# Optimization experiments

Hardware: AMD Instinct MI355X
Metric: run time of the kernel (lower is better)

Reference implementation:

```python
"""One layer of a bidirectional hybrid encoder (Hymba-style parallel head groups) applied to two request
batches with the same weights.

Layer (post-norm, DeepNorm residual scaling, alpha = (2*DEPTH)**0.25):
  p = x @ w_in, with columns split into [q | k | v | u | gate_b | gate_c]
  A: dilated sliding-window attention with mixed dilations (LongNet-style) and ALiBi.
     Configurations (window, dilation) = (128,1), (512,4), (2048,16). Each query attends to
     keys at offsets k*d, |k| <= window/(2d). The three results are combined with weights
     softmax(lse) over the three configurations.
  B: short gated convolution  y = gate_b * conv3_centred(gate_c * u)   (depthwise, width 3)
  mix = concat(rms(A)*g_attn, rms(B)*g_conv) @ w_o
  x = LN1(alpha*x + mix)
  x = LN2(alpha*x + SwiGLU(x))
Inputs : x_prompt (BATCH, SEQ, D_MODEL), x_sample (DEC_BATCH, DEC_SEQ, D_MODEL), weights.
Outputs: (y_prompt (BATCH, SEQ, D_MODEL), y_sample (DEC_BATCH, DEC_SEQ, D_MODEL)).
"""
import math
import jax, jax.numpy as jnp
from jax import lax
import numpy as np

D_MODEL = 1024
BATCH = 8
SEQ = 4096
DEPTH = 1
DEC_BATCH = 2
DEC_SEQ = 16384

ATTN_WIDTH = D_MODEL // 2
CONV_WIDTH = D_MODEL - ATTN_WIDTH
HEAD_DIM = 64
N_ATTN_HEADS = ATTN_WIDTH // HEAD_DIM
ATTN_CONFIGS = ((128, 1), (512, 4), (2048, 16))
BLK = 64
CONV_K = 3
D_FF = ((int(math.ceil(8 * D_MODEL / 3)) + 255) // 256) * 256
IN_WIDTH = 3 * ATTN_WIDTH + 3 * CONV_WIDTH
ALPHA = (2.0 * DEPTH) ** 0.25
BETA = (8.0 * DEPTH) ** -0.25
LN_EPS = 1e-5
NEG = -1e30


def _alibi_slopes():
    return jnp.asarray(np.array([2.0 ** (-8.0 * (h + 1) / N_ATTN_HEADS) for h in range(N_ATTN_HEADS)], dtype=np.float32))


def _layernorm(x, g, b):
    xf = x.astype(jnp.float32)
    mu = jnp.mean(xf, axis=-1, keepdims=True)
    var = jnp.mean(jnp.square(xf - mu), axis=-1, keepdims=True)
    y = (xf - mu) * lax.rsqrt(var + LN_EPS) * g.astype(jnp.float32) + b.astype(jnp.float32)
    return y.astype(x.dtype)


def _rmsnorm(x, g):
    xf = x.astype(jnp.float32)
    y = xf * lax.rsqrt(jnp.mean(jnp.square(xf), axis=-1, keepdims=True) + LN_EPS) * g.astype(jnp.float32)
    return y.astype(x.dtype)


def _dilated_band_attention(q, k, v, window, dilation, slopes):
    """q,k,v: (B,S,H,Dh). Keys gathered by stride: positions with the same residue mod dilation form a
    subsequence of length S/dilation, on which each query sees a centred band of +-window/(2*dilation) steps.
    Returns o (B,S,H,Dh) and lse (B,S,H) in float32."""
    B, S, H, Dh = q.shape
    d = dilation
    half = window // (2 * d)
    n = S // d
    nb = -(-n // BLK)
    n_pad = nb * BLK

    def to_sub(t):
        return t.reshape(B, n, d, H, Dh).transpose(0, 2, 1, 3, 4)

    qs = jnp.pad(to_sub(q), ((0, 0), (0, 0), (0, n_pad - n), (0, 0), (0, 0)))
    qs = qs.reshape(B, d, nb, BLK, H, Dh)
    pad_kv = ((0, 0), (0, 0), (BLK, n_pad - n + BLK), (0, 0), (0, 0))
    kp = jnp.pad(to_sub(k), pad_kv)
    vp = jnp.pad(to_sub(v), pad_kv)
    kb = jnp.concatenate([kp[:, :, o:o + n_pad].reshape(B, d, nb, BLK, H, Dh) for o in (0, BLK, 2 * BLK)], axis=3)
    vb = jnp.concatenate([vp[:, :, o:o + n_pad].reshape(B, d, nb, BLK, H, Dh) for o in (0, BLK, 2 * BLK)], axis=3)

    s = jnp.einsum('bdnqhc,bdnkhc->bdnhqk', qs, kb, preferred_element_type=jnp.float32) * (1.0 / math.sqrt(Dh))
    qi = jnp.arange(nb)[:, None] * BLK + jnp.arange(BLK)[None, :]
    kj = jnp.arange(nb)[:, None] * BLK - BLK + jnp.arange(3 * BLK)[None, :]
    rel = jnp.abs(qi[:, :, None] - kj[:, None, :])
    valid = ((kj >= 0) & (kj < n))[:, None, :] & (rel <= half)
    dist = (rel * d).astype(jnp.float32)
    bias = -slopes[None, :, None, None] * dist[:, None]
    s = jnp.where(valid[:, None], s + bias, NEG)
    m = jnp.max(s, axis=-1, keepdims=True)
    p = jnp.exp(s - m)
    den = jnp.sum(p, axis=-1, keepdims=True)
    lse = (m + jnp.log(den))[..., 0]
    o = jnp.einsum('bdnhqk,bdnkhc->bdnqhc', p / den, vb.astype(jnp.float32))
    o = o.reshape(B, d, n_pad, H, Dh)[:, :, :n].transpose(0, 2, 1, 3, 4).reshape(B, S, H, Dh)
    lse = lse.transpose(0, 1, 2, 4, 3).reshape(B, d, n_pad, H)[:, :, :n].transpose(0, 2, 1, 3).reshape(B, S, H)
    return o, lse


def _mixed_dilated_attention(q, k, v):
    slopes = _alibi_slopes()
    outs, lses = [], []
    for window, dilation in ATTN_CONFIGS:
        o, l = _dilated_band_attention(q, k, v, window, dilation, slopes)
        outs.append(o)
        lses.append(l)
    w = jax.nn.softmax(jnp.stack(lses, axis=-1), axis=-1)
    o = sum(outs[i] * w[..., i:i + 1] for i in range(len(ATTN_CONFIGS)))
    return o.astype(q.dtype)


def _short_conv(u, gate_b, gate_c, conv_w):
    """u, gates: (B,S,C); conv_w: (3,C) depthwise, centred, zero padded."""
    h = gate_c * u
    hp = jnp.pad(h, ((0, 0), (1, 1), (0, 0)))
    c = conv_w[0] * hp[:, :-2] + conv_w[1] * hp[:, 1:-1] + conv_w[2] * hp[:, 2:]
    return gate_b * c


def _layer(x, w_in, conv_w, g_attn, g_conv, w_o, ln1_g, ln1_b, w_gate, w_up, w_down, ln2_g, ln2_b):
    B, S, _ = x.shape
    p = x @ w_in
    A = ATTN_WIDTH
    C = CONV_WIDTH
    q = p[..., 0:A].reshape(B, S, N_ATTN_HEADS, HEAD_DIM)
    k = p[..., A:2 * A].reshape(B, S, N_ATTN_HEADS, HEAD_DIM)
    v = p[..., 2 * A:3 * A].reshape(B, S, N_ATTN_HEADS, HEAD_DIM)
    u = p[..., 3 * A:3 * A + C]
    gate_b = p[..., 3 * A + C:3 * A + 2 * C]
    gate_c = p[..., 3 * A + 2 * C:3 * A + 3 * C]
    attn = _mixed_dilated_attention(q, k, v).reshape(B, S, A)
    conv = _short_conv(u, gate_b, gate_c, conv_w)
    mix = jnp.concatenate([_rmsnorm(attn, g_attn), _rmsnorm(conv, g_conv)], axis=-1) @ w_o
    x = _layernorm(ALPHA * x + mix, ln1_g, ln1_b)
    ffn = (jax.nn.silu(x @ w_gate) * (x @ w_up)) @ w_down
    x = _layernorm(ALPHA * x + ffn, ln2_g, ln2_b)
    return x


def setup_inputs(seed: int = 0) -> dict:
    key = jax.random.key(seed)
    ks = jax.random.split(key, 16)
    f32 = jnp.float32
    nrm = lambda k, s: jax.random.normal(k, s, dtype=f32)
    return {
        "x_prompt": nrm(ks[0], (BATCH, SEQ, D_MODEL)),
        "x_sample": nrm(ks[1], (DEC_BATCH, DEC_SEQ, D_MODEL)),
        "w_in": nrm(ks[2], (D_MODEL, IN_WIDTH)) * D_MODEL ** -0.5,
        "conv_w": nrm(ks[3], (CONV_K, CONV_WIDTH)) * CONV_K ** -0.5,
        "g_attn": 1.0 + 0.02 * nrm(ks[4], (ATTN_WIDTH,)),
        "g_conv": 1.0 + 0.02 * nrm(ks[5], (CONV_WIDTH,)),
        "w_o": nrm(ks[6], (D_MODEL, D_MODEL)) * (D_MODEL ** -0.5) * BETA,
        "ln1_g": 1.0 + 0.02 * nrm(ks[7], (D_MODEL,)),
        "ln1_b": 0.02 * nrm(ks[8], (D_MODEL,)),
        "w_gate": nrm(ks[9], (D_MODEL, D_FF)) * D_MODEL ** -0.5,
        "w_up": nrm(ks[10], (D_MODEL, D_FF)) * D_MODEL ** -0.5,
        "w_down": nrm(ks[11], (D_FF, D_MODEL)) * (D_FF ** -0.5) * BETA,
        "ln2_g": 1.0 + 0.02 * nrm(ks[12], (D_MODEL,)),
        "ln2_b": 0.02 * nrm(ks[13], (D_MODEL,)),
    }


def reference(x_prompt, x_sample, w_in, conv_w, g_attn, g_conv, w_o, ln1_g, ln1_b, w_gate, w_up, w_down, ln2_g, ln2_b):
    y_prompt = x_prompt
    y_sample = x_sample
    for _ in range(DEPTH):
        y_prompt = _layer(y_prompt, w_in, conv_w, g_attn, g_conv, w_o, ln1_g, ln1_b, w_gate, w_up, w_down, ln2_g, ln2_b)
        y_sample = _layer(y_sample, w_in, conv_w, g_attn, g_conv, w_o, ln1_g, ln1_b, w_gate, w_up, w_down, ln2_g, ln2_b)
    return (y_prompt, y_sample)
```

## Files before the change

### kernel.hip

```cpp
#include <hip/hip_runtime.h>
#include <hip/hip_cooperative_groups.h>
#include <cstdio>
#include <cstdint>
#include <cmath>
namespace cg = cooperative_groups;
namespace pg8 {
#define PG8_LAS __attribute__((address_space(3)))
typedef unsigned short bf16_t;
typedef short bf16x8 __attribute__((ext_vector_type(8)));
typedef float f32x4 __attribute__((ext_vector_type(4)));
typedef unsigned u32x4 __attribute__((ext_vector_type(4)));
constexpr int BM = 256, BK = 64, HALF = 128, HTB = HALF * BK * 2  , STAGE_BYTES = 8 * HTB, NXCD = 8, WGM = 8;

__host__ __device__ __forceinline__ int lds_byte(int r, int c) { const int st = (r >> 4) * 2 + (c >> 5), rr = r & 15, cc = c & 31, ob = rr * 64 + cc * 2; return st * 1024 + (ob ^ (((ob >> 9) & 1) << 5)); }
__host__ __device__ __forceinline__ void stage_rc(int b, int& R, int& C) { const int st = b / 1024, sb = b % 1024, swz = sb ^ (((sb >> 9) & 1) << 5); R = (st >> 1) * 16 + swz / 64; C = (st & 1) * 32 + (swz % 64) / 2; }
__host__ __device__ __forceinline__ int perm32(int rho) { const int n = rho >> 4, i = rho & 15; return 8 * (i >> 2) + 4 * n + (i & 3); }

struct Unit { int pm, pn; };
struct Gemm { const bf16_t* A; const bf16_t* Bt; int M, N, K; };

struct StaticOrder {
    int nM, nN, nwg, G, c;
    __host__ __device__ void init(int M, int N, int G_, int c_) { nM = M / BM; nN = N / BM; nwg = nM * nN; G = G_; c = c_; }
    __host__ __device__ bool next(int i, Unit& u) const {
// ... 161 lines not shown
#pragma unroll
                for (int m = 0; m < 4; ++m)
#pragma unroll
                    for (int n = 0; n < 2; ++n) acc[a][b][m][n] = (f32x4){0.f, 0.f, 0.f, 0.f};
        cur = nxt; cA = nA; cB = nB; ++ui;
        if constexpr (ALIGN_EPI) { if (wr == 1) PG8_BAR; }
    }
    PG8_WAIT_V(0);
    if constexpr (!ALIGN_EPI) { if (wr == 0) PG8_BAR; }
    PG8_BAR;
    if constexpr (Epi::AFTER_DRAIN) { E.fused(acc, cur, wr, wc, fr, fq, lds, wid, lane); S.done(cur); }
#undef PG8_SA
#undef PG8_SB
#undef PG8_STAGE
#undef PG8_LDA
#undef PG8_LDB
#undef PG8_MMA
#undef PG8_WAIT_V
#undef PG8_WAIT_L
#undef PG8_BAR
#undef PG8_SCHED
}
}

constexpr int NWAVES = 8;
constexpr int DM = 1024, MTOT = 65536, MP = 32768, NIN = 3072, FF = 2816, NGU = 2 * FF;
constexpr float LN_EPS = 1e-5f, ALPHA = 1.189207115002721f  , LOG2E = 1.4426950408889634f;
constexpr size_t MiB = 1u << 20;
constexpr size_t WS_WIN = 1 * MiB, WS_WO = 7 * MiB, WS_WGU = 9 * MiB, WS_WD = 20 * MiB;
constexpr size_t WS_P = 32 * MiB;
constexpr size_t WS_Y1 = 160 * MiB;
constexpr size_t WS_X1B = 32 * MiB;
constexpr size_t WS_H = 160 * MiB;
constexpr size_t WS_END = 512 * MiB;
constexpr int RING_BYTES = 131072, XCH_OFF = RING_BYTES, LDS_BYTES = 147456;

#define GAS __attribute__((address_space(1)))
#define LAS __attribute__((address_space(3)))
typedef unsigned short bf16;
typedef unsigned v4u __attribute__((ext_vector_type(4)));
typedef unsigned v2u __attribute__((ext_vector_type(2)));
typedef float f32x4 __attribute__((ext_vector_type(4)));
typedef float f32x16 __attribute__((ext_vector_type(16)));
typedef short bf16x8 __attribute__((ext_vector_type(8)));
typedef short v4i16_t __attribute__((ext_vector_type(4)));
#define LDS_WAIT() asm volatile("s_waitcnt lgkmcnt(0)" ::: "memory")
__device__ __forceinline__ unsigned f2bf(float f) { unsigned u = __builtin_bit_cast(unsigned, f); return (u + 0x7fffu + ((u >> 16) & 1u)) >> 16; }
__device__ __forceinline__ unsigned pk2(float lo, float hi) { return f2bf(lo) | (f2bf(hi) << 16); }
__device__ __forceinline__ float bflo(unsigned w) { return __uint_as_float(w << 16); }
__device__ __forceinline__ float bfhi(unsigned w) { return __uint_as_float(w & 0xffff0000u); }
__device__ __forceinline__ float wave_sum(float v) {
#pragma unroll
    for (int o = 1; o < 64; o <<= 1) v += __shfl_xor(v, o);
    return v;
}

__device__ __forceinline__ void transpose_item(const float* W, int K, int N, bf16* WT, int mode, LAS float* scr, int item, int lane) {
    const int nblk = N / 32, kb = item / nblk, nb = item % nblk, k0 = 64 * kb, n0 = 32 * nb;
#pragma unroll 8
    for (int i = 0; i < 32; ++i) { const int kk = 2 * i + (lane >> 5); scr[kk * 33 + (lane & 31)] = W[(size_t)(k0 + kk) * N + n0 + (lane & 31)]; }
    LDS_WAIT(); asm volatile("" ::: "memory");
    const int rb = (mode == 0) ? n0 : (2 * (n0 & ~127) + (n0 & 127) + (mode == 2 ? 128 : 0));
    const int c = lane & 7;
#pragma unroll
    for (int j = 0; j < 4; ++j) { const int n = (lane >> 3) + 8 * j; const LAS float* s = scr + (8 * c) * 33 + n;
        v4u o; o.x = pk2(s[0 * 33], s[1 * 33]); o.y = pk2(s[2 * 33], s[3 * 33]); o.z = pk2(s[4 * 33], s[5 * 33]); o.w = pk2(s[6 * 33], s[7 * 33]);
        *(v4u*)(WT + (size_t)(rb + n) * K + k0 + 8 * c) = o; }
    LDS_WAIT(); asm volatile("" ::: "memory");
}

__device__ __forceinline__ void attn_task(const bf16* __restrict__ P, bf16* __restrict__ MIX, const float* __restrict__ g_attn, LAS unsigned char* lds,
                                          int row0, int r, int wave, int lane, int parity) {
    const int i = lane & 31, hi = lane >> 5, h = wave;
    const int S = row0 < MP ? 4096 : 16384;
    const int seq_lo = row0 & ~(S - 1), seq_hi = seq_lo + S;
    const int qtok = row0 + r + 16 * i;
    LAS unsigned char* wl = lds + wave * 16384;
    bf16x8 qf[4];
    { const bf16* qp = P + (size_t)qtok * NIN + h * 64 + hi * 8;
#pragma unroll
      for (int d0 = 0; d0 < 4; ++d0) qf[d0] = *(const bf16x8*)(qp + 16 * d0); }
    const float slope2 = __builtin_amdgcn_exp2f(-(float)(h + 1)) * LOG2E;
    const float cs = 0.125f * LOG2E;
    f32x16 o0, o1;
#pragma unroll
    for (int k = 0; k < 16; ++k) { o0[k] = 0.f; o1[k] = 0.f; }
    float mref = 0.f, l = 0.f;
    const int kkey = lane >> 3, kchA = (lane & 7) ^ (lane >> 4);
    const int vkey = (lane & 31) >> 2, vch = ((lane >> 5) & 1) * 4 + (lane & 3);
    const char* Pk = (const char*)P + (size_t)(512 + h * 64) * 2;
    const char* Pv = (const char*)P + (size_t)(1024 + h * 64) * 2 + vch * 16;
    const int tokb = row0 + r;
#define CH_PARAMS(c, D, dl0) int D, dl0; if ((c) < 5) { D = 16; dl0 = -1024 + 512 * (c); } else if ((c) < 13) { D = 4; dl0 = -256 + 128 * ((c) - 5); } else { D = 1; dl0 = -64 + 32 * ((c) - 13); }
#define ISSUE(c, b) do { CH_PARAMS(c, D_, dl_) const int t0_ = tokb + dl_; \
        _Pragma("unroll") for (int n = 0; n < 4; ++n) { int tk = t0_ + D_ * (8 * n + kkey); tk = tk < seq_lo ? seq_lo : (tk >= seq_hi ? seq_hi - 1 : tk); \
            __builtin_amdgcn_global_load_lds((const unsigned*)(Pk + (size_t)tk * (NIN * 2) + (((n & 1) ? (kchA ^ 4) : kchA) << 4)), (LAS unsigned*)(wl + (b) * 8192 + n * 1024), 16, 0, 0); } \
        _Pragma("unroll") for (int n = 0; n < 4; ++n) { int tv = t0_ + D_ * (8 * n + vkey); tv = tv < seq_lo ? seq_lo : (tv >= seq_hi ? seq_hi - 1 : tv); \
            __builtin_amdgcn_global_load_lds((const unsigned*)(Pv + (size_t)tv * (NIN * 2)), (LAS unsigned*)(wl + (b) * 8192 + 4096 + n * 1024), 16, 0, 0); } } while (0)
    LDS_WAIT();
    ISSUE(0, 0);
    const int koff = i * 128, ksw = (i >> 1) & 7;
    const int voff = (4 * hi + ((lane & 15) >> 2)) * 64 + ((lane >> 4) & 1) * 32 + (lane & 3) * 8;
    for (int c = 0; c < 33; ++c) {
        const int b = c & 1;
        LDS_WAIT();
        if (c + 1 < 33) { ISSUE(c + 1, b ^ 1); asm volatile("s_waitcnt vmcnt(8)" ::: "memory"); }
        else asm volatile("s_waitcnt vmcnt(0)" ::: "memory");
        const LAS unsigned char* kb = wl + b * 8192 + koff;
        f32x16 s;
#pragma unroll
        for (int k = 0; k < 16; ++k) s[k] = 0.f;
#pragma unroll
        for (int d0 = 0; d0 < 4; ++d0) { const bf16x8 kf = *(const LAS bf16x8*)(kb + (((2 * d0 + hi) ^ ksw) << 4)); s = __builtin_amdgcn_mfma_f32_32x32x16_bf16(kf, qf[d0], s, 0, 0, 0); }
        CH_PARAMS(c, D, dl0)
        const float Df = (float)D, Xf = (float)(16 * i - dl0 - 4 * D * hi);
        const float xlo = fmaxf(-64.f * Df, (float)(qtok - seq_hi + 1)), xhi = fminf(64.f * Df, (float)(qtok - seq_lo));
        float cmax = -INFINITY;
#pragma unroll
        for (int rr = 0; rr < 16; ++rr) { const float crr = (float)((rr & 3) + 8 * (rr >> 2));
            const float xf = fmaf(Df, -crr, Xf);
            float tv = fmaf(s[rr], cs, fmaf(fabsf(xf), -slope2, -mref));
            tv = (xf >= xlo && xf <= xhi) ? tv : -INFINITY;
            s[rr] = tv; cmax = fmaxf(cmax, tv); }
        cmax = fmaxf(cmax, __shfl_xor(cmax, 32));
        if (__any(cmax > 8.f)) {
            const float dl = cmax > 8.f ? cmax : 0.f; mref += dl;
            const float f = __builtin_amdgcn_exp2f(-dl); l *= f;
#pragma unroll
            for (int k = 0; k < 16; ++k) { s[k] -= dl; o0[k] *= f; o1[k] *= f; }
        }
        float ps = 0.f;
#pragma unroll
        for (int k = 0; k < 16; ++k) { s[k] = __builtin_amdgcn_exp2f(s[k]); ps += s[k]; }
        l += ps;
        v4u pw0, pw1;
        pw0.x = pg8::cvt_pk_bf16(s[0], s[1]); pw0.y = pg8::cvt_pk_bf16(s[2], s[3]); pw0.z = pg8::cvt_pk_bf16(s[4], s[5]); pw0.w = pg8::cvt_pk_bf16(s[6], s[7]);
        pw1.x = pg8::cvt_pk_bf16(s[8], s[9]); pw1.y = pg8::cvt_pk_bf16(s[10], s[11]); pw1.z = pg8::cvt_pk_bf16(s[12], s[13]); pw1.w = pg8::cvt_pk_bf16(s[14], s[15]);
        const bf16x8 pb0 = __builtin_bit_cast(bf16x8, pw0), pb1 = __builtin_bit_cast(bf16x8, pw1);
        const LAS unsigned char* vb = wl + b * 8192 + 4096 + voff;
#define VTR(off) __builtin_amdgcn_ds_read_tr16_b64_v4i16((LAS v4i16_t*)(vb + (off)))
#define VFR(st, d0) ({ const v4i16_t lo_ = VTR((4 * (st) + (d0)) * 512), hi_ = VTR((4 * (st) + (d0)) * 512 + 1024); (bf16x8){lo_[0], lo_[1], lo_[2], lo_[3], hi_[0], hi_[1], hi_[2], hi_[3]}; })
        { const bf16x8 v00 = VFR(0, 0), v01 = VFR(0, 1), v10 = VFR(1, 0), v11 = VFR(1, 1);
          o0 = __builtin_amdgcn_mfma_f32_32x32x16_bf16(v00, pb0, o0, 0, 0, 0); o1 = __builtin_amdgcn_mfma_f32_32x32x16_bf16(v01, pb0, o1, 0, 0, 0);
          o0 = __builtin_amdgcn_mfma_f32_32x32x16_bf16(v10, pb1, o0, 0, 0, 0); o1 = __builtin_amdgcn_mfma_f32_32x32x16_bf16(v11, pb1, o1, 0, 0, 0); }
#undef VFR
#undef VTR
    }
#undef ISSUE
#undef CH_PARAMS
    l += __shfl_xor(l, 32);
    const float inv = 1.0f / l;
    float ssq = 0.f;
#pragma unroll
    for (int k = 0; k < 16; ++k) { o0[k] *= inv; o1[k] *= inv; ssq += o0[k] * o0[k] + o1[k] * o1[k]; }
    ssq += __shfl_xor(ssq, 32);
    LAS float* xch = (LAS float*)(lds + XCH_OFF + parity * 1024);
    if (hi == 0) xch[h * 32 + i] = ssq;
    __syncthreads();
    float tot = 0.f;
#pragma unroll
    for (int hh = 0; hh < 8; ++hh) tot += xch[hh * 32 + i];
    const float rstd = 1.0f / sqrtf(tot * (1.0f / 512.0f) + LN_EPS);
    LAS unsigned char* stg = wl;
#pragma unroll
    for (int d0 = 0; d0 < 2; ++d0)
#pragma unroll
        for (int g4 = 0; g4 < 4; ++g4) { const f32x4 gv = *(const f32x4*)(g_attn + h * 64 + 32 * d0 + 8 * g4 + 4 * hi);
            float a0, a1, a2, a3;
            if (d0 == 0) { a0 = o0[4 * g4]; a1 = o0[4 * g4 + 1]; a2 = o0[4 * g4 + 2]; a3 = o0[4 * g4 + 3]; } else { a0 = o1[4 * g4]; a1 = o1[4 * g4 + 1]; a2 = o1[4 * g4 + 2]; a3 = o1[4 * g4 + 3]; }
            v2u w; w.x = pg8::cvt_pk_bf16(a0 * rstd * gv[0], a1 * rstd * gv[1]); w.y = pg8::cvt_pk_bf16(a2 * rstd * gv[2], a3 * rstd * gv[3]);
            *(LAS v2u*)(stg + i * 144 + (32 * d0 + 8 * g4 + 4 * hi) * 2) = w; }
    LDS_WAIT();
#pragma unroll
    for (int n = 0; n < 4; ++n) { const int row = 8 * n + (lane >> 3), ch = lane & 7; const v4u v = *(const LAS v4u*)(stg + row * 144 + ch * 16);
        *(v4u*)(MIX + (size_t)(row0 + r + 16 * row) * DM + h * 64 + ch * 8) = v; }
    LDS_WAIT();
}

__device__ __forceinline__ void conv_rows(const bf16* __restrict__ P, bf16* __restrict__ MIX, const float* __restrict__ conv_w, const float* __restrict__ g_conv, int t0, int lane) {
    const int S = t0 < MP ? 4096 : 16384;
    const int seq_lo = t0 & ~(S - 1), seq_hi = seq_lo + S;
    const int ch0 = 8 * lane;
    float w0[8], w1[8], w2[8], gc[8];
#pragma unroll
    for (int j = 0; j < 2; ++j) { const f32x4 a = *(const f32x4*)(conv_w + ch0 + 4 * j), b = *(const f32x4*)(conv_w + 512 + ch0 + 4 * j), c = *(const f32x4*)(conv_w + 1024 + ch0 + 4 * j), g = *(const f32x4*)(g_conv + ch0 + 4 * j);
#pragma unroll
        for (int k = 0; k < 4; ++k) { w0[4 * j + k] = a[k]; w1[4 * j + k] = b[k]; w2[4 * j + k] = c[k]; gc[4 * j + k] = g[k]; } }
    const bf16* Pu = P + 1536 + ch0; const bf16* Pgb = P + 2048 + ch0; const bf16* Pgc = P + 2560 + ch0;
#define HROW(dst, t) do { if ((t) >= seq_lo && (t) < seq_hi) { const v4u uu = *(const v4u*)(Pu + (size_t)(t) * NIN), cc = *(const v4u*)(Pgc + (size_t)(t) * NIN); \
        dst[0] = bflo(uu.x) * bflo(cc.x); dst[1] = bfhi(uu.x) * bfhi(cc.x); dst[2] = bflo(uu.y) * bflo(cc.y); dst[3] = bfhi(uu.y) * bfhi(cc.y); \
        dst[4] = bflo(uu.z) * bflo(cc.z); dst[5] = bfhi(uu.z) * bfhi(cc.z); dst[6] = bflo(uu.w) * bflo(cc.w); dst[7] = bfhi(uu.w) * bfhi(cc.w); } \
        else { _Pragma("unroll") for (int k_ = 0; k_ < 8; ++k_) dst[k_] = 0.f; } } while (0)
    float hp[8], hc[8], hn[8];
    HROW(hp, t0 - 1); HROW(hc, t0);
    for (int t = t0; t < t0 + 32; ++t) {
        HROW(hn, t + 1);
        const v4u bb = *(const v4u*)(Pgb + (size_t)t * NIN);
        float gb[8] = {bflo(bb.x), bfhi(bb.x), bflo(bb.y), bfhi(bb.y), bflo(bb.z), bfhi(bb.z), bflo(bb.w), bfhi(bb.w)};
        float y[8]; float ssq = 0.f;
#pragma unroll
        for (int k = 0; k < 8; ++k) { y[k] = gb[k] * (w0[k] * hp[k] + w1[k] * hc[k] + w2[k] * hn[k]); ssq += y[k] * y[k]; }
        ssq = wave_sum(ssq);
        const float rstd = 1.0f / sqrtf(ssq * (1.0f / 512.0f) + LN_EPS);
        v4u o; o.x = pk2(y[0] * rstd * gc[0], y[1] * rstd * gc[1]); o.y = pk2(y[2] * rstd * gc[2], y[3] * rstd * gc[3]); o.z = pk2(y[4] * rstd * gc[4], y[5] * rstd * gc[5]); o.w = pk2(y[6] * rstd * gc[6], y[7] * rstd * gc[7]);
        *(v4u*)(MIX + (size_t)t * DM + 512 + ch0) = o;
#pragma unroll
        for (int k = 0; k < 8; ++k) { hp[k] = hc[k]; hc[k] = hn[k]; }
    }
#undef HROW
}

template <bool TO_BF16> __device__ __forceinline__ void ln_rows(const float* Y, float* OF, bf16* OB, const float* __restrict__ g, const float* __restrict__ bta, int gw, int ngw, int lane) {
    f32x4 gv[4], bv[4];
#pragma unroll
    for (int j = 0; j < 4; ++j) { gv[j] = *((const f32x4*)g + lane + 64 * j); bv[j] = *((const f32x4*)bta + lane + 64 * j); }
    for (int m = gw; m < MTOT; m += ngw) {
        const f32x4* xr = (const f32x4*)(Y + (size_t)m * DM) + lane;
        f32x4 v[4]; float s = 0.f;
#pragma unroll
        for (int j = 0; j < 4; ++j) { v[j] = xr[64 * j]; s += (v[j][0] + v[j][1]) + (v[j][2] + v[j][3]); }
        const float mean = wave_sum(s) * (1.f / DM); float s2 = 0.f;
#pragma unroll
        for (int j = 0; j < 4; ++j) { v[j] = v[j] - mean; s2 += (v[j][0] * v[j][0] + v[j][1] * v[j][1]) + (v[j][2] * v[j][2] + v[j][3] * v[j][3]); }
        const float rstd = 1.f / sqrtf(wave_sum(s2) * (1.f / DM) + LN_EPS);
#pragma unroll
        for (int j = 0; j < 4; ++j) { const f32x4 o = v[j] * rstd * gv[j] + bv[j];
            if (TO_BF16) { v2u w; w.x = pk2(o[0], o[1]); w.y = pk2(o[2], o[3]); *((v2u*)(OB + (size_t)m * DM) + lane + 64 * j) = w; }
            else *((f32x4*)(OF + (size_t)m * DM) + lane + 64 * j) = o; }
    }
}

struct Args { const float* in[14]; float* out; unsigned char* ws; };
__global__ void __launch_bounds__(NWAVES * 64, 2) hymba_fwd(Args a) {
    extern __shared__ __attribute__((aligned(16))) unsigned char lds_raw[];
    cg::grid_group grid = cg::this_grid();
    LAS unsigned char* lds = (LAS unsigned char*)lds_raw;
    const int tid = threadIdx.x, lane = tid & 63, wave = __builtin_amdgcn_readfirstlane(tid >> 6);
    const int G = gridDim.x, bx = blockIdx.x;
    const int vcu = (G % 8 == 0) ? (bx % 8) * (G / 8) + bx / 8 : bx;
    const int gw = vcu * NWAVES + wave, NGW = G * NWAVES;
    const float *x_p = a.in[0], *x_s = a.in[1], *w_in = a.in[2], *conv_w = a.in[3], *g_attn = a.in[4], *g_conv = a.in[5], *w_o = a.in[6], *ln1_g = a.in[7], *ln1_b = a.in[8],
                *w_gate = a.in[9], *w_up = a.in[10], *w_down = a.in[11], *ln2_g = a.in[12], *ln2_b = a.in[13];
    unsigned char* ws = a.ws;
    bf16 *Win_t = (bf16*)(ws + WS_WIN), *Wo_t = (bf16*)(ws + WS_WO), *Wgu_t = (bf16*)(ws + WS_WGU), *Wd_t = (bf16*)(ws + WS_WD);
    bf16 *XB = (bf16*)a.out, *MIX = (bf16*)a.out, *Pb = (bf16*)(ws + WS_P), *X1B = (bf16*)(ws + WS_X1B), *HB = (bf16*)(ws + WS_H);
    float* Y1 = (float*)(ws + WS_Y1);

    {
        LAS float* scr = (LAS float*)(lds + wave * 16384);
        constexpr int I_IN = (DM / 64) * (NIN / 32), I_O = (DM / 64) * (DM / 32), I_G = (DM / 64) * (FF / 32), I_D = (FF / 64) * (DM / 32);
        constexpr int NITEMS = I_IN + I_O + 2 * I_G + I_D;
        for (int it = gw; it < NITEMS; it += NGW) {
            int r = it;
            if (r < I_IN) { transpose_item(w_in, DM, NIN, Win_t, 0, scr, r, lane); continue; } r -= I_IN;
            if (r < I_O) { transpose_item(w_o, DM, DM, Wo_t, 0, scr, r, lane); continue; } r -= I_O;
            if (r < I_G) { transpose_item(w_gate, DM, FF, Wgu_t, 1, scr, r, lane); continue; } r -= I_G;
            if (r < I_G) { transpose_item(w_up, DM, FF, Wgu_t, 2, scr, r, lane); continue; } r -= I_G;
            transpose_item(w_down, FF, DM, Wd_t, 0, scr, r, lane);
        }
        const int gt = vcu * (NWAVES * 64) + tid, ngt = G * NWAVES * 64;
        constexpr int NGRP = MTOT * DM / 8, NGRP_P = MP * DM / 8;
        for (int q = gt; q < NGRP; q += ngt) {
            const float* src = q < NGRP_P ? x_p + (size_t)q * 8 : x_s + (size_t)(q - NGRP_P) * 8;
            const f32x4 v0 = *(const f32x4*)src, v1 = *(const f32x4*)(src + 4);
            v4u o; o.x = pk2(v0[0], v0[1]); o.y = pk2(v0[2], v0[3]); o.z = pk2(v1[0], v1[1]); o.w = pk2(v1[2], v1[3]);
            *(v4u*)(XB + (size_t)q * 8) = o;
        }
    }
    grid.sync();
    {
        pg8::Gemm g{XB, Win_t, MTOT, NIN, DM}; pg8::StaticOrder S; S.init(MTOT, NIN, G, bx);
        pg8::EpiStoreBf16 E{Pb, NIN};
        pg8::gemm_phase<pg8::EpiStoreBf16, pg8::StaticOrder, true, true>(lds, g, S, E);
    }
    grid.sync();
    {
        for (int k = 0; k < 8; ++k) { const int task = vcu * 8 + k; attn_task(Pb, MIX, g_attn, lds, (task >> 4) * 512, task & 15, wave, lane, k & 1); }
        __syncthreads();
        for (int t = gw; t < MTOT / 32; t += NGW) conv_rows(Pb, MIX, conv_w, g_conv, t * 32, lane);
    }
    grid.sync();
    {
        pg8::Gemm g{MIX, Wo_t, MTOT, DM, DM}; pg8::StaticOrder S; S.init(MTOT, DM, G, bx);
        pg8::EpiRes<false> E{x_p, x_s, MP, Y1, ALPHA};
        pg8::gemm_phase<pg8::EpiRes<false>, pg8::StaticOrder, true, true>(lds, g, S, E);
    }
    grid.sync();
    ln_rows<true>(Y1, nullptr, X1B, ln1_g, ln1_b, gw, NGW, lane);
    grid.sync();
    {
        pg8::Gemm g{X1B, Wgu_t, MTOT, NGU, DM}; pg8::StaticOrder S; S.init(MTOT, NGU, G, bx);
        pg8::EpiSwiglu E{HB, FF};
        pg8::gemm_phase<pg8::EpiSwiglu, pg8::StaticOrder, true, true>(lds, g, S, E);
    }
    grid.sync();
    {
        pg8::Gemm g{HB, Wd_t, MTOT, DM, FF}; pg8::StaticOrder S; S.init(MTOT, DM, G, bx);
        pg8::EpiRes<true> E{X1B, nullptr, MTOT, a.out, ALPHA};
        pg8::gemm_phase<pg8::EpiRes<true>, pg8::StaticOrder, true, true>(lds, g, S, E);
    }
    grid.sync();
    ln_rows<false>(a.out, a.out, nullptr, ln2_g, ln2_b, gw, NGW, lane);
}

extern "C" void kernel_launch(void* const* d_in, const int* in_sizes, int n_in, void* d_out, int out_size, void* d_ws, size_t ws_size, hipStream_t stream) {
    static int grid = 0;
    if (grid == 0) {
        if (n_in != 14 || out_size != MTOT * DM || ws_size < WS_END) { fprintf(stderr, "kernel_launch: unexpected shapes (n_in %d, out %d, ws %zu); nothing launched\n", n_in, out_size, ws_size); grid = -1; return; }
        int dev = 0, cus = 0, per_cu = 0;
        if (hipGetDevice(&dev) != hipSuccess || hipDeviceGetAttribute(&cus, hipDeviceAttributeMultiprocessorCount, dev) != hipSuccess) { grid = -1; return; }
        if (hipFuncSetAttribute((const void*)hymba_fwd, hipFuncAttributeMaxDynamicSharedMemorySize, LDS_BYTES) != hipSuccess) { fprintf(stderr, "kernel_launch: hipFuncSetAttribute failed\n"); grid = -1; return; }
        if (hipOccupancyMaxActiveBlocksPerMultiprocessor(&per_cu, (const void*)hymba_fwd, NWAVES * 64, LDS_BYTES) != hipSuccess || per_cu < 1) { fprintf(stderr, "kernel_launch: occupancy query says %d\n", per_cu); per_cu = 1; }
        (void)hipGetLastError();
        grid = cus * 1;
    }
    if (grid < 0) return;
    Args a{};
    for (int i = 0; i < 14; ++i) a.in[i] = (const float*)d_in[i];
    a.out = (float*)d_out; a.ws = (unsigned char*)d_ws;
    void* args[] = {&a};
    hipError_t e = hipLaunchCooperativeKernel((const void*)hymba_fwd, dim3(grid), dim3(NWAVES * 64), args, LDS_BYTES, stream);
    if (e != hipSuccess) fprintf(stderr, "kernel_launch: cooperative launch failed: %s (grid %d)\n", hipGetErrorString(e), grid);
}
```

Before: 2.381 ms.

## Split dilated attention into two passes, register K prefetch, XCD-hierarchical grid barrier

Attention is split into two passes. Pass 0 handles the dilation-16 and dilation-4 chunks per query group and writes partial outputs plus an LSE to workspace. Pass 1 runs the dense local window, resumes from those partials and applies the RMS norm. K tiles now load straight into registers with a three-deep rotating prefetch, V uses a four-slot LDS ring, and edge and non-edge templates drop clamping in interior tiles. Every grid.sync is replaced by a custom two-level barrier, per-XCD then top-level, built on atomic counters that a host memset zeroes before each launch. This adds an extra barrier and a partial-result round trip through memory, and the hand-written barrier has a spin timeout that could break correctness.

```diff
diff --git a/kernel.hip b/kernel.hip
--- a/kernel.hip
+++ b/kernel.hip
@@ -217,8 +217,10 @@
 constexpr size_t WS_Y1 = 160 * MiB;
 constexpr size_t WS_X1B = 32 * MiB;
 constexpr size_t WS_H = 160 * MiB;
+constexpr size_t WS_LSE = 416 * MiB;
 constexpr size_t WS_END = 512 * MiB;
-constexpr int RING_BYTES = 131072, XCH_OFF = RING_BYTES, LDS_BYTES = 147456;
+constexpr int RING_BYTES = 131072, XCH_OFF = RING_BYTES, MISC_OFF = RING_BYTES + 4096, LDS_BYTES = 147456;
+constexpr size_t CTL_ZERO_BYTES = 65536;
 
 #define GAS __attribute__((address_space(1)))
 #define LAS __attribute__((address_space(3)))
@@ -254,112 +256,162 @@
     LDS_WAIT(); asm volatile("" ::: "memory");
 }
 
-__device__ __forceinline__ void attn_task(const bf16* __restrict__ P, bf16* __restrict__ MIX, const float* __restrict__ g_attn, LAS unsigned char* lds,
-                                          int row0, int r, int wave, int lane, int parity) {
+__device__ __forceinline__ float fma_abs1(float a, float b, float c) { float r; asm("v_fma_f32 %0, |%1|, %2, %3" : "=v"(r) : "v"(a), "v"(b), "v"(c)); return r; }
+__device__ __forceinline__ float fma_s(float a, float b, float c) { float r; asm("v_fma_f32 %0, %1, %2, %3" : "=v"(r) : "v"(a), "v"(b), "v"(c)); return r; }
+__device__ __forceinline__ float sub_s(float a, float b) { float r; asm("v_sub_f32 %0, %1, %2" : "=v"(r) : "v"(a), "v"(b)); return r; }
+typedef float f32x2_t __attribute__((ext_vector_type(2))); typedef __bf16 bf16x2_t __attribute__((ext_vector_type(2)));
+__device__ __forceinline__ unsigned cvtpk_m(float lo, float hi) { f32x2_t v = {lo, hi}; bf16x2_t b = __builtin_convertvector(v, bf16x2_t); return __builtin_bit_cast(unsigned, b); }
+__device__ __forceinline__ void gld16(const char* src, LAS unsigned char* dst) { __builtin_amdgcn_global_load_lds((const unsigned*)src, (LAS unsigned*)dst, 16, 0, 0); }
+template <int PASS, bool EDGE>
+__device__ __forceinline__ void attn_task(const bf16* __restrict__ P, bf16* PART, float* LSE, bf16* __restrict__ MIX, const float* __restrict__ g_attn, LAS unsigned char* lds,
+                                          int row0, int r, int seq_lo, int seq_hi, int wave, int lane, int parity) {
+    constexpr int QS = PASS == 0 ? 16 : 1, NCH = PASS == 0 ? 13 : 5;
     const int i = lane & 31, hi = lane >> 5, h = wave;
-    const int S = row0 < MP ? 4096 : 16384;
-    const int seq_lo = row0 & ~(S - 1), seq_hi = seq_lo + S;
-    const int qtok = row0 + r + 16 * i;
+    const int tokb = PASS == 0 ? row0 + r : row0 + 32 * r;
+    const int qtok = tokb + QS * i;
     LAS unsigned char* wl = lds + wave * 16384;
+    const int vkey = (lane & 31) >> 2, vch = ((lane >> 5) & 1) * 4 + (lane & 3);
+    const unsigned kcolq = (unsigned)((512 + h * 64) * 2 + hi * 16), vcol = (unsigned)((1024 + h * 64) * 2 + vch * 16);
+    const unsigned vkeyb = (unsigned)vkey * 6144u;
+    const char* Pc = (const char*)P;
+#define ATT_CH_PARAMS(c, D, dl0) int D, dl0; if (PASS == 0) { if ((c) < 5) { D = 16; dl0 = -1024 + 512 * (c); } else { D = 4; dl0 = -256 + 128 * ((c) - 5); } } else { D = 1; dl0 = -64 + 32 * (c); }
+#define ATT_KLOAD(c, KF) do { ATT_CH_PARAMS(c, D_, dl_) int tk = tokb + dl_ + D_ * i; if (EDGE) tk = min(max(tk, seq_lo), seq_hi - 1); \
+        const char* kp_ = Pc + (size_t)((unsigned)tk * 6144u + kcolq); \
+        asm volatile("global_load_dwordx4 %0, %4, off\n\tglobal_load_dwordx4 %1, %4, off offset:32\n\tglobal_load_dwordx4 %2, %4, off offset:64\n\tglobal_load_dwordx4 %3, %4, off offset:96" \
+                     : "=&v"(KF[0]), "=&v"(KF[1]), "=&v"(KF[2]), "=&v"(KF[3]) : "v"(kp_) : "memory"); } while (0)
+#define ATT_KPIN(KF) do { asm volatile("" : "+v"(KF[0]), "+v"(KF[1]), "+v"(KF[2]), "+v"(KF[3]) :: "memory"); __builtin_amdgcn_sched_barrier(0); } while (0)
+#define ATT_VISSUE(c, slot) do { ATT_CH_PARAMS(c, D_, dl_) const int t0_ = tokb + dl_; \
+        if (EDGE) { \
+            _Pragma("unroll") for (int n = 0; n < 4; ++n) { int tv = t0_ + D_ * (8 * n + vkey); tv = min(max(tv, seq_lo), seq_hi - 1); \
+                gld16(Pc + (size_t)((unsigned)tv * 6144u + vcol), wl + (slot) * 4096 + n * 1024); } \
+        } else { \
+            const char* sb_ = Pc + (size_t)((unsigned)t0_ * 6144u); const unsigned vv_ = vkeyb * (unsigned)D_ + vcol; \
+            _Pragma("unroll") for (int n = 0; n < 4; ++n) gld16(sb_ + (size_t)((unsigned)(n * 8 * D_) * 6144u) + (size_t)vv_, wl + (slot) * 4096 + n * 1024); \
+        } } while (0)
     bf16x8 qf[4];
     { const bf16* qp = P + (size_t)qtok * NIN + h * 64 + hi * 8;
 #pragma unroll
       for (int d0 = 0; d0 < 4; ++d0) qf[d0] = *(const bf16x8*)(qp + 16 * d0); }
-    const float slope2 = __builtin_amdgcn_exp2f(-(float)(h + 1)) * LOG2E;
+    const float nslope2 = -__builtin_amdgcn_exp2f(-(float)(h + 1)) * LOG2E;
     const float cs = 0.125f * LOG2E;
-    f32x16 o0, o1;
-#pragma unroll
-    for (int k = 0; k < 16; ++k) { o0[k] = 0.f; o1[k] = 0.f; }
-    float mref = 0.f, l = 0.f;
-    const int kkey = lane >> 3, kchA = (lane & 7) ^ (lane >> 4);
-    const int vkey = (lane & 31) >> 2, vch = ((lane >> 5) & 1) * 4 + (lane & 3);
-    const char* Pk = (const char*)P + (size_t)(512 + h * 64) * 2;
-    const char* Pv = (const char*)P + (size_t)(1024 + h * 64) * 2 + vch * 16;
-    const int tokb = row0 + r;
-#define CH_PARAMS(c, D, dl0) int D, dl0; if ((c) < 5) { D = 16; dl0 = -1024 + 512 * (c); } else if ((c) < 13) { D = 4; dl0 = -256 + 128 * ((c) - 5); } else { D = 1; dl0 = -64 + 32 * ((c) - 13); }
-#define ISSUE(c, b) do { CH_PARAMS(c, D_, dl_) const int t0_ = tokb + dl_; \
-        _Pragma("unroll") for (int n = 0; n < 4; ++n) { int tk = t0_ + D_ * (8 * n + kkey); tk = tk < seq_lo ? seq_lo : (tk >= seq_hi ? seq_hi - 1 : tk); \
-            __builtin_amdgcn_global_load_lds((const unsigned*)(Pk + (size_t)tk * (NIN * 2) + (((n & 1) ? (kchA ^ 4) : kchA) << 4)), (LAS unsigned*)(wl + (b) * 8192 + n * 1024), 16, 0, 0); } \
-        _Pragma("unroll") for (int n = 0; n < 4; ++n) { int tv = t0_ + D_ * (8 * n + vkey); tv = tv < seq_lo ? seq_lo : (tv >= seq_hi ? seq_hi - 1 : tv); \
-            __builtin_amdgcn_global_load_lds((const unsigned*)(Pv + (size_t)tv * (NIN * 2)), (LAS unsigned*)(wl + (b) * 8192 + 4096 + n * 1024), 16, 0, 0); } } while (0)
+    f32x16 o0, o1; float mref, l;
+    if (PASS == 0) {
+#pragma unroll
+        for (int k = 0; k < 16; ++k) { o0[k] = 0.f; o1[k] = 0.f; }
+        mref = 0.f; l = 0.f;
+    } else {
+        const bf16* pp = PART + (size_t)qtok * 512 + h * 64 + 4 * hi;
+#pragma unroll
+        for (int g4 = 0; g4 < 4; ++g4) { const v2u w0 = *(const v2u*)(pp + 8 * g4), w1 = *(const v2u*)(pp + 32 + 8 * g4);
+            o0[4 * g4] = bflo(w0.x); o0[4 * g4 + 1] = bfhi(w0.x); o0[4 * g4 + 2] = bflo(w0.y); o0[4 * g4 + 3] = bfhi(w0.y);
+            o1[4 * g4] = bflo(w1.x); o1[4 * g4 + 1] = bfhi(w1.x); o1[4 * g4 + 2] = bflo(w1.y); o1[4 * g4 + 3] = bfhi(w1.y); }
+        mref = LSE[(size_t)qtok * 8 + h]; l = hi == 0 ? 1.f : 0.f;
+    }
+    asm volatile("" ::: "memory");
     LDS_WAIT();
-    ISSUE(0, 0);
-    const int koff = i * 128, ksw = (i >> 1) & 7;
+    bf16x8 kA[4], kB[4], kC[4];
+    ATT_VISSUE(0, 0); ATT_KLOAD(0, kA); ATT_VISSUE(1, 1); ATT_KLOAD(1, kB); ATT_VISSUE(2, 2);
     const int voff = (4 * hi + ((lane & 15) >> 2)) * 64 + ((lane >> 4) & 1) * 32 + (lane & 3) * 8;
-    for (int c = 0; c < 33; ++c) {
-        const int b = c & 1;
-        LDS_WAIT();
-        if (c + 1 < 33) { ISSUE(c + 1, b ^ 1); asm volatile("s_waitcnt vmcnt(8)" ::: "memory"); }
-        else asm volatile("s_waitcnt vmcnt(0)" ::: "memory");
-        const LAS unsigned char* kb = wl + b * 8192 + koff;
-        f32x16 s;
-#pragma unroll
-        for (int k = 0; k < 16; ++k) s[k] = 0.f;
-#pragma unroll
-        for (int d0 = 0; d0 < 4; ++d0) { const bf16x8 kf = *(const LAS bf16x8*)(kb + (((2 * d0 + hi) ^ ksw) << 4)); s = __builtin_amdgcn_mfma_f32_32x32x16_bf16(kf, qf[d0], s, 0, 0, 0); }
-        CH_PARAMS(c, D, dl0)
-        const float Df = (float)D, Xf = (float)(16 * i - dl0 - 4 * D * hi);
-        const float xlo = fmaxf(-64.f * Df, (float)(qtok - seq_hi + 1)), xhi = fminf(64.f * Df, (float)(qtok - seq_lo));
-        float cmax = -INFINITY;
-#pragma unroll
-        for (int rr = 0; rr < 16; ++rr) { const float crr = (float)((rr & 3) + 8 * (rr >> 2));
-            const float xf = fmaf(Df, -crr, Xf);
-            float tv = fmaf(s[rr], cs, fmaf(fabsf(xf), -slope2, -mref));
-            tv = (xf >= xlo && xf <= xhi) ? tv : -INFINITY;
-            s[rr] = tv; cmax = fmaxf(cmax, tv); }
-        cmax = fmaxf(cmax, __shfl_xor(cmax, 32));
-        if (__any(cmax > 8.f)) {
-            const float dl = cmax > 8.f ? cmax : 0.f; mref += dl;
-            const float f = __builtin_amdgcn_exp2f(-dl); l *= f;
-#pragma unroll
-            for (int k = 0; k < 16; ++k) { s[k] -= dl; o0[k] *= f; o1[k] *= f; }
-        }
-        float ps = 0.f;
-#pragma unroll
-        for (int k = 0; k < 16; ++k) { s[k] = __builtin_amdgcn_exp2f(s[k]); ps += s[k]; }
-        l += ps;
-        v4u pw0, pw1;
-        pw0.x = pg8::cvt_pk_bf16(s[0], s[1]); pw0.y = pg8::cvt_pk_bf16(s[2], s[3]); pw0.z = pg8::cvt_pk_bf16(s[4], s[5]); pw0.w = pg8::cvt_pk_bf16(s[6], s[7]);
-        pw1.x = pg8::cvt_pk_bf16(s[8], s[9]); pw1.y = pg8::cvt_pk_bf16(s[10], s[11]); pw1.z = pg8::cvt_pk_bf16(s[12], s[13]); pw1.w = pg8::cvt_pk_bf16(s[14], s[15]);
-        const bf16x8 pb0 = __builtin_bit_cast(bf16x8, pw0), pb1 = __builtin_bit_cast(bf16x8, pw1);
-        const LAS unsigned char* vb = wl + b * 8192 + 4096 + voff;
 #define VTR(off) __builtin_amdgcn_ds_read_tr16_b64_v4i16((LAS v4i16_t*)(vb + (off)))
 #define VFR(st, d0) ({ const v4i16_t lo_ = VTR((4 * (st) + (d0)) * 512), hi_ = VTR((4 * (st) + (d0)) * 512 + 1024); (bf16x8){lo_[0], lo_[1], lo_[2], lo_[3], hi_[0], hi_[1], hi_[2], hi_[3]}; })
-        { const bf16x8 v00 = VFR(0, 0), v01 = VFR(0, 1), v10 = VFR(1, 0), v11 = VFR(1, 1);
-          o0 = __builtin_amdgcn_mfma_f32_32x32x16_bf16(v00, pb0, o0, 0, 0, 0); o1 = __builtin_amdgcn_mfma_f32_32x32x16_bf16(v01, pb0, o1, 0, 0, 0);
-          o0 = __builtin_amdgcn_mfma_f32_32x32x16_bf16(v10, pb1, o0, 0, 0, 0); o1 = __builtin_amdgcn_mfma_f32_32x32x16_bf16(v11, pb1, o1, 0, 0, 0); }
+#define ATT_STEP(c, KUSE, KLD) do { \
+        LDS_WAIT(); asm volatile("" ::: "memory"); \
+        if ((c) + 2 < NCH) ATT_KLOAD((c) + 2, KLD); \
+        if ((c) + 3 < NCH) ATT_VISSUE((c) + 3, ((c) + 3) & 3); \
+        { const int rem_ = NCH - 1 - (c); \
+          if (rem_ >= 3) asm volatile("s_waitcnt vmcnt(20)" ::: "memory"); else if (rem_ == 2) asm volatile("s_waitcnt vmcnt(16)" ::: "memory"); \
+          else if (rem_ == 1) asm volatile("s_waitcnt vmcnt(8)" ::: "memory"); else asm volatile("s_waitcnt vmcnt(0)" ::: "memory"); } \
+        ATT_KPIN(KUSE); \
+        f32x16 s; \
+        _Pragma("unroll") for (int k = 0; k < 16; ++k) s[k] = 0.f; \
+        _Pragma("unroll") for (int d0 = 0; d0 < 4; ++d0) s = __builtin_amdgcn_mfma_f32_32x32x16_bf16(KUSE[d0], qf[d0], s, 0, 0, 0); \
+        asm volatile("s_nop 15\n\ts_nop 7" : "+v"(s));               \
+        ATT_CH_PARAMS(c, D, dl0) \
+        const float Df = (float)D, Xf = (float)(QS * i - dl0 - 4 * D * hi), lim = 64.f * Df, nm = -mref; \
+        const float xlo = fmaxf(-lim, (float)(qtok - seq_hi + 1)), xhi = fminf(lim, (float)(qtok - seq_lo)); \
+        const float D1 = Df, D2 = 2.f * Df, D3 = 3.f * Df; \
+        float cmax = -INFINITY; \
+        _Pragma("unroll") for (int g = 0; g < 4; ++g) { const float Xg = Xf - 8.f * Df * (float)g; \
+            _Pragma("unroll") for (int j = 0; j < 4; ++j) { const int rr = 4 * g + j; \
+                const float xf = j == 0 ? Xg : sub_s(Xg, j == 1 ? D1 : (j == 2 ? D2 : D3)); \
+                float tv = fma_s(s[rr], cs, fma_abs1(xf, nslope2, nm)); \
+                if (EDGE) tv = (xf >= xlo && xf <= xhi) ? tv : -INFINITY; else tv = (fabsf(xf) <= lim) ? tv : -INFINITY; \
+                s[rr] = tv; cmax = fmaxf(cmax, tv); } } \
+        cmax = fmaxf(cmax, __shfl_xor(cmax, 32)); \
+        if (__any(cmax > 8.f)) { \
+            const float dl = cmax > 8.f ? cmax : 0.f; mref += dl; \
+            const float f = __builtin_amdgcn_exp2f(-dl); l *= f; \
+            _Pragma("unroll") for (int k = 0; k < 16; ++k) { s[k] -= dl; o0[k] *= f; o1[k] *= f; } \
+        } \
+        float ps = 0.f; \
+        _Pragma("unroll") for (int k = 0; k < 16; ++k) { s[k] = __builtin_amdgcn_exp2f(s[k]); ps += s[k]; } \
+        l += ps; \
+        v4u pw0, pw1; \
+        pw0.x = cvtpk_m(s[0], s[1]); pw0.y = cvtpk_m(s[2], s[3]); pw0.z = cvtpk_m(s[4], s[5]); pw0.w = cvtpk_m(s[6], s[7]); \
+        pw1.x = cvtpk_m(s[8], s[9]); pw1.y = cvtpk_m(s[10], s[11]); pw1.z = cvtpk_m(s[12], s[13]); pw1.w = cvtpk_m(s[14], s[15]); \
+        const bf16x8 pb0 = __builtin_bit_cast(bf16x8, pw0), pb1 = __builtin_bit_cast(bf16x8, pw1); \
+        const LAS unsigned char* vb = wl + ((c) & 3) * 4096 + voff; \
+        { const bf16x8 v00 = VFR(0, 0), v01 = VFR(0, 1), v10 = VFR(1, 0), v11 = VFR(1, 1); \
+          o0 = __builtin_amdgcn_mfma_f32_32x32x16_bf16(v00, pb0, o0, 0, 0, 0); o1 = __builtin_amdgcn_mfma_f32_32x32x16_bf16(v01, pb0, o1, 0, 0, 0); \
+          o0 = __builtin_amdgcn_mfma_f32_32x32x16_bf16(v10, pb1, o0, 0, 0, 0); o1 = __builtin_amdgcn_mfma_f32_32x32x16_bf16(v11, pb1, o1, 0, 0, 0); } \
+    } while (0)
+    for (int c0 = 0; c0 < NCH; c0 += 3) {
+        ATT_STEP(c0, kA, kC);
+        if (c0 + 1 < NCH) ATT_STEP(c0 + 1, kB, kA);
+        if (c0 + 2 < NCH) ATT_STEP(c0 + 2, kC, kB);
+    }
+#undef ATT_STEP
 #undef VFR
 #undef VTR
-    }
-#undef ISSUE
-#undef CH_PARAMS
+#undef ATT_VISSUE
+#undef ATT_KLOAD
+#undef ATT_KPIN
+#undef ATT_CH_PARAMS
+    asm volatile("s_waitcnt vmcnt(0)" ::: "memory");
     l += __shfl_xor(l, 32);
     const float inv = 1.0f / l;
-    float ssq = 0.f;
-#pragma unroll
-    for (int k = 0; k < 16; ++k) { o0[k] *= inv; o1[k] *= inv; ssq += o0[k] * o0[k] + o1[k] * o1[k]; }
-    ssq += __shfl_xor(ssq, 32);
-    LAS float* xch = (LAS float*)(lds + XCH_OFF + parity * 1024);
-    if (hi == 0) xch[h * 32 + i] = ssq;
-    __syncthreads();
-    float tot = 0.f;
-#pragma unroll
-    for (int hh = 0; hh < 8; ++hh) tot += xch[hh * 32 + i];
-    const float rstd = 1.0f / sqrtf(tot * (1.0f / 512.0f) + LN_EPS);
+    float sc = inv;
+    if (PASS == 0) {
+        if (hi == 0) LSE[(size_t)qtok * 8 + h] = mref + __builtin_amdgcn_logf(l);
+    } else {
+        float ssq = 0.f;
+#pragma unroll
+        for (int k = 0; k < 16; ++k) { const float a = o0[k] * inv, bb = o1[k] * inv; ssq += a * a + bb * bb; }
+        ssq += __shfl_xor(ssq, 32);
+        LAS float* xch = (LAS float*)(lds + XCH_OFF + parity * 1024);
+        if (hi == 0) xch[h * 32 + i] = ssq;
+        __syncthreads();
+        float tot = 0.f;
+#pragma unroll
+        for (int hh = 0; hh < 8; ++hh) tot += xch[hh * 32 + i];
+        sc = inv / sqrtf(tot * (1.0f / 512.0f) + LN_EPS);
+    }
     LAS unsigned char* stg = wl;
 #pragma unroll
     for (int d0 = 0; d0 < 2; ++d0)
 #pragma unroll
-        for (int g4 = 0; g4 < 4; ++g4) { const f32x4 gv = *(const f32x4*)(g_attn + h * 64 + 32 * d0 + 8 * g4 + 4 * hi);
+        for (int g4 = 0; g4 < 4; ++g4) {
+            f32x4 gv = {1.f, 1.f, 1.f, 1.f};
+            if (PASS == 1) gv = *(const f32x4*)(g_attn + h * 64 + 32 * d0 + 8 * g4 + 4 * hi);
             float a0, a1, a2, a3;
             if (d0 == 0) { a0 = o0[4 * g4]; a1 = o0[4 * g4 + 1]; a2 = o0[4 * g4 + 2]; a3 = o0[4 * g4 + 3]; } else { a0 = o1[4 * g4]; a1 = o1[4 * g4 + 1]; a2 = o1[4 * g4 + 2]; a3 = o1[4 * g4 + 3]; }
-            v2u w; w.x = pg8::cvt_pk_bf16(a0 * rstd * gv[0], a1 * rstd * gv[1]); w.y = pg8::cvt_pk_bf16(a2 * rstd * gv[2], a3 * rstd * gv[3]);
+            v2u w; w.x = pg8::cvt_pk_bf16(a0 * sc * gv[0], a1 * sc * gv[1]); w.y = pg8::cvt_pk_bf16(a2 * sc * gv[2], a3 * sc * gv[3]);
             *(LAS v2u*)(stg + i * 144 + (32 * d0 + 8 * g4 + 4 * hi) * 2) = w; }
     LDS_WAIT();
+    bf16* OUT = PASS == 0 ? PART : MIX; const int ldo = PASS == 0 ? 512 : DM;
 #pragma unroll
     for (int n = 0; n < 4; ++n) { const int row = 8 * n + (lane >> 3), ch = lane & 7; const v4u v = *(const LAS v4u*)(stg + row * 144 + ch * 16);
-        *(v4u*)(MIX + (size_t)(row0 + r + 16 * row) * DM + h * 64 + ch * 8) = v; }
+        *(v4u*)(OUT + (size_t)(tokb + QS * row) * ldo + h * 64 + ch * 8) = v; }
     LDS_WAIT();
+}
+template <int PASS> __device__ __forceinline__ void attn_pass(const bf16* P, bf16* PART, float* LSE, bf16* MIX, const float* g_attn, LAS unsigned char* lds, int vcu, int wave, int lane) {
+    for (int k = 0; k < 8; ++k) {
+        const int task = vcu * 8 + k, row0 = (task >> 4) * 512, r = task & 15;
+        const int S = row0 < MP ? 4096 : 16384, seq_lo = row0 & ~(S - 1), seq_hi = seq_lo + S;
+        const bool edge = PASS == 0 ? (row0 - 1024 < seq_lo || row0 + 1536 > seq_hi) : (row0 - 64 < seq_lo || row0 + 576 > seq_hi);
+        if (edge) attn_task<PASS, true>(P, PART, LSE, MIX, g_attn, lds, row0, r, seq_lo, seq_hi, wave, lane, k & 1);
+        else attn_task<PASS, false>(P, PART, LSE, MIX, g_attn, lds, row0, r, seq_lo, seq_hi, wave, lane, k & 1);
+    }
 }
 
 __device__ __forceinline__ void conv_rows(const bf16* __restrict__ P, bf16* __restrict__ MIX, const float* __restrict__ conv_w, const float* __restrict__ g_conv, int t0, int lane) {
@@ -415,6 +467,74 @@
     }
 }
 
+#define XB_TMO      128
+#define XB_XCNT(j)  (256  + 64 * (j))
+#define XB_XSUB(j)  (1280 + 64 * (j))
+#define XB_XGEN(j)  (2304 + 64 * (j))
+#define XB_TOP      3328
+#define XB_TOPGEN   3392
+#define XCD_BAR_WORDS 3456
+#define XB_SPIN_CAP (1u << 18)
+
+__device__ __forceinline__ unsigned xb_ld(unsigned* p)              { return __hip_atomic_load(p, __ATOMIC_RELAXED, __HIP_MEMORY_SCOPE_AGENT); }
+__device__ __forceinline__ unsigned xb_add(unsigned* p, unsigned v) { return __hip_atomic_fetch_add(p, v, __ATOMIC_RELAXED, __HIP_MEMORY_SCOPE_AGENT); }
+__device__ __forceinline__ unsigned xb_xcc_id() { return (unsigned)__builtin_amdgcn_s_getreg((3 << 11) | 20) & 0xFu; }
+#define XB_SPIN(cond, bar) do { unsigned _sp = 0; while (cond) { __builtin_amdgcn_s_sleep(1); \
+    if ((++_sp & 255u) == 0u) { if (xb_ld(&(bar)[XB_TMO])) break; if (_sp > XB_SPIN_CAP) { atomicAdd(&(bar)[XB_TMO], 1u); break; } } } } while (0)
+
+struct XcdBarrier {
+    unsigned* bar; unsigned x;
+    volatile LAS unsigned* st;
+};
+
+__device__ __forceinline__ XcdBarrier xcd_barrier_post(unsigned* bar, volatile LAS unsigned* st) {
+    XcdBarrier b; b.bar = bar; b.x = xb_xcc_id(); b.st = st;
+    if (threadIdx.x == 0) (void)xb_add(&bar[XB_XCNT(b.x)], 1u);
+    return b;
+}
+__device__ __forceinline__ void xcd_barrier_complete(unsigned* bar, unsigned x, unsigned& nloc, unsigned& nx) {
+    const unsigned G = gridDim.x * gridDim.y * gridDim.z;
+    unsigned sum, cnt, mine, sp = 0u;
+    for (;;) {
+        sum = 0u; cnt = 0u; mine = 0u;
+#pragma unroll
+        for (unsigned j = 0; j < 16; ++j) { const unsigned c = xb_ld(&bar[XB_XCNT(j)]); sum += c; cnt += (c > 0u) ? 1u : 0u; mine = (j == x) ? c : mine; }
+        if (sum == G) break;
+        __builtin_amdgcn_s_sleep(1);
+        if ((++sp & 255u) == 0u) { if (xb_ld(&bar[XB_TMO])) break; if (sp > XB_SPIN_CAP) { atomicAdd(&bar[XB_TMO], 1u); break; } }
+    }
+    nloc = mine > 0u ? mine : 1u; nx = cnt > 0u ? cnt : 1u;
+}
+
+__device__ __forceinline__ void xcd_barrier(const XcdBarrier& b) {
+    asm volatile("s_waitcnt vmcnt(0)" ::: "memory");
+    __syncthreads();
+    if (threadIdx.x == 0) {
+        unsigned* bar = b.bar;
+        __builtin_amdgcn_s_waitcnt(0);
+        unsigned nloc = b.st[0], nx = b.st[1];
+        if (nloc == 0u) { xcd_barrier_complete(bar, b.x, nloc, nx); b.st[0] = nloc; b.st[1] = nx; }
+        const unsigned old = xb_add(&bar[XB_XSUB(b.x)], 1u);
+        const unsigned gen = old / nloc;
+        if (old + 1u == (gen + 1u) * nloc) {
+            __builtin_amdgcn_fence(__ATOMIC_RELEASE, "agent");
+            asm volatile("s_waitcnt vmcnt(0)" ::: "memory");
+            const unsigned og = xb_add(&bar[XB_TOP], 1u);
+            const unsigned tg = og / nx;
+            if (og + 1u == (tg + 1u) * nx) xb_add(&bar[XB_TOPGEN], 1u);
+            else XB_SPIN(xb_ld(&bar[XB_TOPGEN]) == tg, bar);
+            __builtin_amdgcn_fence(__ATOMIC_ACQUIRE, "agent");
+            xb_add(&bar[XB_XGEN(b.x)], 1u);
+            asm volatile("s_waitcnt vmcnt(0)" ::: "memory");
+        } else {
+            XB_SPIN(xb_ld(&bar[XB_XGEN(b.x)]) == gen, bar);
+            __builtin_amdgcn_fence(__ATOMIC_ACQUIRE, "agent");
+            asm volatile("s_waitcnt vmcnt(0)" ::: "memory");
+        }
+    }
+    __syncthreads();
+}
+
 struct Args { const float* in[14]; float* out; unsigned char* ws; };
 __global__ void __launch_bounds__(NWAVES * 64, 2) hymba_fwd(Args a) {
     extern __shared__ __attribute__((aligned(16))) unsigned char lds_raw[];
@@ -428,8 +548,12 @@
                 *w_gate = a.in[9], *w_up = a.in[10], *w_down = a.in[11], *ln2_g = a.in[12], *ln2_b = a.in[13];
     unsigned char* ws = a.ws;
     bf16 *Win_t = (bf16*)(ws + WS_WIN), *Wo_t = (bf16*)(ws + WS_WO), *Wgu_t = (bf16*)(ws + WS_WGU), *Wd_t = (bf16*)(ws + WS_WD);
-    bf16 *XB = (bf16*)a.out, *MIX = (bf16*)a.out, *Pb = (bf16*)(ws + WS_P), *X1B = (bf16*)(ws + WS_X1B), *HB = (bf16*)(ws + WS_H);
-    float* Y1 = (float*)(ws + WS_Y1);
+    bf16 *XB = (bf16*)a.out, *PART = (bf16*)a.out, *MIX = (bf16*)((unsigned char*)a.out + 128 * MiB), *Pb = (bf16*)(ws + WS_P), *X1B = (bf16*)(ws + WS_X1B), *HB = (bf16*)(ws + WS_H);
+    float* Y1 = (float*)(ws + WS_Y1); float* LSE = (float*)(ws + WS_LSE);
+    volatile LAS unsigned* MISC = (volatile LAS unsigned*)(lds + MISC_OFF);
+    if (tid < 32) MISC[tid] = 0u;
+    __syncthreads();
+    const XcdBarrier bar = xcd_barrier_post((unsigned*)ws, MISC + 8);
 
     {
         LAS float* scr = (LAS float*)(lds + wave * 16384);
@@ -458,33 +582,34 @@
         pg8::EpiStoreBf16 E{Pb, NIN};
         pg8::gemm_phase<pg8::EpiStoreBf16, pg8::StaticOrder, true, true>(lds, g, S, E);
     }
-    grid.sync();
+    xcd_barrier(bar);
     {
-        for (int k = 0; k < 8; ++k) { const int task = vcu * 8 + k; attn_task(Pb, MIX, g_attn, lds, (task >> 4) * 512, task & 15, wave, lane, k & 1); }
-        __syncthreads();
+        attn_pass<0>(Pb, PART, LSE, MIX, g_attn, lds, vcu, wave, lane);
         for (int t = gw; t < MTOT / 32; t += NGW) conv_rows(Pb, MIX, conv_w, g_conv, t * 32, lane);
-    }
-    grid.sync();
+        xcd_barrier(bar);
+        attn_pass<1>(Pb, PART, LSE, MIX, g_attn, lds, vcu, wave, lane);
+    }
+    xcd_barrier(bar);
     {
         pg8::Gemm g{MIX, Wo_t, MTOT, DM, DM}; pg8::StaticOrder S; S.init(MTOT, DM, G, bx);
         pg8::EpiRes<false> E{x_p, x_s, MP, Y1, ALPHA};
         pg8::gemm_phase<pg8::EpiRes<false>, pg8::StaticOrder, true, true>(lds, g, S, E);
     }
-    grid.sync();
+    xcd_barrier(bar);
     ln_rows<true>(Y1, nullptr, X1B, ln1_g, ln1_b, gw, NGW, lane);
-    grid.sync();
+    xcd_barrier(bar);
     {
         pg8::Gemm g{X1B, Wgu_t, MTOT, NGU, DM}; pg8::StaticOrder S; S.init(MTOT, NGU, G, bx);
         pg8::EpiSwiglu E{HB, FF};
         pg8::gemm_phase<pg8::EpiSwiglu, pg8::StaticOrder, true, true>(lds, g, S, E);
     }
-    grid.sync();
+    xcd_barrier(bar);
     {
         pg8::Gemm g{HB, Wd_t, MTOT, DM, FF}; pg8::StaticOrder S; S.init(MTOT, DM, G, bx);
         pg8::EpiRes<true> E{X1B, nullptr, MTOT, a.out, ALPHA};
         pg8::gemm_phase<pg8::EpiRes<true>, pg8::StaticOrder, true, true>(lds, g, S, E);
     }
-    grid.sync();
+    xcd_barrier(bar);
     ln_rows<false>(a.out, a.out, nullptr, ln2_g, ln2_b, gw, NGW, lane);
 }
 
@@ -503,6 +628,7 @@
     Args a{};
     for (int i = 0; i < 14; ++i) a.in[i] = (const float*)d_in[i];
     a.out = (float*)d_out; a.ws = (unsigned char*)d_ws;
+    if (hipMemsetAsync(d_ws, 0, CTL_ZERO_BYTES, stream) != hipSuccess) { fprintf(stderr, "kernel_launch: memset of the barrier words failed\n"); return; }
     void* args[] = {&a};
     hipError_t e = hipLaunchCooperativeKernel((const void*)hymba_fwd, dim3(grid), dim3(NWAVES * 64), args, LDS_BYTES, stream);
     if (e != hipSuccess) fprintf(stderr, "kernel_launch: cooperative launch failed: %s (grid %d)\n", hipGetErrorString(e), grid);
```

Measured after the change: 2.150 ms. 1.11x faster.
